# Optimization experiments

Hardware: AMD Instinct MI355X
Metric: run time of the kernel (lower is better)

## Reference

```python
"""One layer of a hybrid decoder trunk with parallel token-mixer branches and a Griffin-style gated merge.

Layer l (pre-norm residual):
  h  = RMSNorm(x)
  [q_a, k_a, v_a, q_r, k_r, v_r, g_r, z_a, z_r] = h @ W_in        (single combined input projection)
  A  = sliding-window GQA (window 128, QK-norm, NoPE, learned per-head sinks) over banded 128-blocks
  R  = chunkwise retention (multi-scale decay, xPos-style rotation, per-head RMS group norm, swish gate)
  m  = sigmoid(z_a) * (A @ W_branch_attn) + sigmoid(z_r) * (R @ W_branch_ret)
  x  = x + m @ W_out
  x  = x + SwiGLU(RMSNorm(x))
Inputs : x (BATCH, SEQ, D_MODEL) float32 plus per-layer parameters stacked on a leading DEPTH axis.
Output : (BATCH, SEQ, D_MODEL).
"""
import jax, jax.numpy as jnp
from jax import lax
import numpy as np

D_MODEL = 1024
BATCH = 8
SEQ = 8192
DEPTH = 1

EPS = 1e-6
HEAD_DIM = 64
N_Q_HEADS = D_MODEL // 64
N_KV_HEADS = max(1, N_Q_HEADS // 8)
GROUP = N_Q_HEADS // N_KV_HEADS
WINDOW = 128
BLOCK = 128
RET_HEADS = D_MODEL // 256
RET_QK_DIM = 256
RET_V_DIM = 512
RET_CHUNK = 128
RET_ROT_BASE = 10000.0
D_FF = ((-(-8 * D_MODEL // 3) + 255) // 256) * 256

ATT_Q = N_Q_HEADS * HEAD_DIM
ATT_KV = N_KV_HEADS * HEAD_DIM
RET_QK = RET_HEADS * RET_QK_DIM
RET_V = RET_HEADS * RET_V_DIM
IN_SPLITS = (ATT_Q, ATT_KV, ATT_KV, RET_QK, RET_QK, RET_V, RET_V, D_MODEL, D_MODEL)
D_IN = sum(IN_SPLITS)


def rmsnorm(x, gain):
    xf = x.astype(jnp.float32)
    xf = xf * lax.rsqrt(jnp.mean(xf * xf, axis=-1, keepdims=True) + EPS)
    return (xf * gain.astype(jnp.float32)).astype(x.dtype)


def rms_group_norm(x):
    xf = x.astype(jnp.float32)
    return xf * lax.rsqrt(jnp.mean(xf * xf, axis=-1, keepdims=True) + EPS)


def sliding_window_attention(q, k, v, q_gain, k_gain, sinks):
    """q: (B,S,HQ,hd); k,v: (B,S,HKV,hd); causal window of WINDOW tokens incl. self."""
    b, s, _, _ = q.shape
    nb = s // BLOCK
    q = rmsnorm(q, q_gain)
    k = rmsnorm(k, k_gain)
    qb = q.reshape(b, nb, BLOCK, N_KV_HEADS, GROUP, HEAD_DIM)
    kb = k.reshape(b, nb, BLOCK, N_KV_HEADS, HEAD_DIM)
    vb = v.reshape(b, nb, BLOCK, N_KV_HEADS, HEAD_DIM)
    pad = ((0, 0), (1, 0), (0, 0), (0, 0), (0, 0))
    k_band = jnp.concatenate([jnp.pad(kb, pad)[:, :-1], kb], axis=2)
    v_band = jnp.concatenate([jnp.pad(vb, pad)[:, :-1], vb], axis=2)
    scores = jnp.einsum('bnqkgd,bnskd->bnkgqs', qb, k_band).astype(jnp.float32) * (HEAD_DIM ** -0.5)
    blk = jnp.arange(nb)[:, None, None]
    q_pos = blk * BLOCK + jnp.arange(BLOCK)[None, :, None]
    k_pos = blk * BLOCK - BLOCK + jnp.arange(2 * BLOCK)[None, None, :]
    allowed = (k_pos <= q_pos) & (k_pos > q_pos - WINDOW) & (k_pos >= 0)
    scores = jnp.where(allowed[None, :, None, None], scores, -jnp.inf)
    sink = sinks.astype(jnp.float32).reshape(N_KV_HEADS, GROUP)[None, None, :, :, None, None]
    sink = jnp.broadcast_to(sink, scores.shape[:-1] + (1,))
    probs = jax.nn.softmax(jnp.concatenate([scores, sink], axis=-1), axis=-1)[..., :-1]
    out = jnp.einsum('bnkgqs,bnskd->bnqkgd', probs.astype(v.dtype), v_band)
    return out.reshape(b, s, N_Q_HEADS * HEAD_DIM)


def rotate_every_two(x):
    x1 = x[..., 0::2]
    x2 = x[..., 1::2]
    return jnp.stack((-x2, x1), axis=-1).reshape(x.shape)


def retention_chunkwise(q, k, v):
    """q,k: (B,S,H,dk); v: (B,S,H,dv). Chunkwise-recurrent retention with per-head decay gamma_h."""
    b, s, _, _ = q.shape
    n = s // RET_CHUNK
    q = q.astype(jnp.float32)
    k = k.astype(jnp.float32) * (RET_QK_DIM ** -0.5)
    v = v.astype(jnp.float32)
    pos = jnp.arange(s, dtype=jnp.float32)
    theta = 1.0 / (RET_ROT_BASE ** jnp.linspace(0.0, 1.0, RET_QK_DIM // 2, dtype=jnp.float32))
    ang = jnp.repeat(pos[:, None] * theta[None, :], 2, axis=-1)[None, :, None, :]
    cos, sin = jnp.cos(ang), jnp.sin(ang)
    q = q * cos + rotate_every_two(q) * sin
    k = k * cos + rotate_every_two(k) * sin
    log_gamma = jnp.log(1.0 - 2.0 ** (-5.0 - jnp.arange(RET_HEADS, dtype=jnp.float32)))
    i = jnp.arange(RET_CHUNK, dtype=jnp.float32)
    diff = i[:, None] - i[None, :]
    causal = diff >= 0
    decay_inner = jnp.where(causal[None], jnp.exp(jnp.where(causal, diff, 0.0)[None] * log_gamma[:, None, None]), 0.0)
    xi = jnp.exp((i + 1.0)[None, :] * log_gamma[:, None])
    zeta = jnp.exp((RET_CHUNK - 1.0 - i)[None, :] * log_gamma[:, None])
    gamma_chunk = jnp.exp(RET_CHUNK * log_gamma)

    def to_chunks(t):
        return t.reshape(b, n, RET_CHUNK, RET_HEADS, t.shape[-1]).transpose(1, 0, 3, 2, 4)

    def step(state, qkv):
        qc, kc, vc = qkv
        inner = jnp.einsum('bhid,bhjd->bhij', qc, kc) * decay_inner
        out = jnp.einsum('bhij,bhjv->bhiv', inner, vc)
        out = out + jnp.einsum('bhid,bhdv->bhiv', qc, state) * xi[None, :, :, None]
        state = gamma_chunk[None, :, None, None] * state + jnp.einsum('bhjd,bhjv->bhdv', kc * zeta[None, :, :, None], vc)
        return state, out

    state0 = jnp.zeros((b, RET_HEADS, RET_QK_DIM, RET_V_DIM), jnp.float32)
    _, out = lax.scan(step, state0, (to_chunks(q), to_chunks(k), to_chunks(v)))
    return out.transpose(1, 0, 3, 2, 4).reshape(b, s, RET_HEADS, RET_V_DIM)


def setup_inputs(seed: int = 0) -> dict:
    key = jax.random.key(seed)
    ks = jax.random.split(key, 14)
    L = DEPTH
    nrm = lambda k, shape, fan_in: jax.random.normal(k, shape, jnp.float32) * (fan_in ** -0.5)
    gain = lambda k, shape: 1.0 + 0.02 * jax.random.normal(k, shape, jnp.float32)
    return {
        "x": jax.random.normal(ks[0], (BATCH, SEQ, D_MODEL), jnp.float32),
        "norm_mix_gain": gain(ks[1], (L, D_MODEL)),
        "w_in": nrm(ks[2], (L, D_MODEL, D_IN), D_MODEL),
        "q_norm_gain": gain(ks[3], (L, HEAD_DIM)),
        "k_norm_gain": gain(ks[4], (L, HEAD_DIM)),
        "attn_sinks": 0.5 * jax.random.normal(ks[5], (L, N_Q_HEADS), jnp.float32),
        "w_branch_attn": nrm(ks[6], (L, ATT_Q, D_MODEL), ATT_Q),
        "w_branch_ret": nrm(ks[7], (L, RET_V, D_MODEL), RET_V),
        "w_out": nrm(ks[8], (L, D_MODEL, D_MODEL), D_MODEL),
        "norm_ffn_gain": gain(ks[9], (L, D_MODEL)),
        "w_ffn_gate": nrm(ks[10], (L, D_MODEL, D_FF), D_MODEL),
        "w_ffn_up": nrm(ks[11], (L, D_MODEL, D_FF), D_MODEL),
        "w_ffn_down": nrm(ks[12], (L, D_FF, D_MODEL), D_FF),
    }


def reference(x, norm_mix_gain, w_in, q_norm_gain, k_norm_gain, attn_sinks, w_branch_attn, w_branch_ret, w_out, norm_ffn_gain, w_ffn_gate, w_ffn_up, w_ffn_down):
    b, s, _ = x.shape
    split_points = list(np.cumsum(IN_SPLITS)[:-1])
    for l in range(DEPTH):
        h = rmsnorm(x, norm_mix_gain[l])
        proj = jnp.einsum('bsd,de->bse', h, w_in[l])
        q_a, k_a, v_a, q_r, k_r, v_r, g_r, z_a, z_r = jnp.split(proj, split_points, axis=-1)
        attn = sliding_window_attention(
            q_a.reshape(b, s, N_Q_HEADS, HEAD_DIM),
            k_a.reshape(b, s, N_KV_HEADS, HEAD_DIM),
            v_a.reshape(b, s, N_KV_HEADS, HEAD_DIM),
            q_norm_gain[l], k_norm_gain[l], attn_sinks[l])
        ret = retention_chunkwise(
            q_r.reshape(b, s, RET_HEADS, RET_QK_DIM),
            k_r.reshape(b, s, RET_HEADS, RET_QK_DIM),
            v_r.reshape(b, s, RET_HEADS, RET_V_DIM))
        ret = (jax.nn.silu(g_r.astype(jnp.float32)) * rms_group_norm(ret).reshape(b, s, RET_V)).astype(x.dtype)
        branch_a = jnp.einsum('bse,ed->bsd', attn, w_branch_attn[l])
        branch_r = jnp.einsum('bse,ed->bsd', ret, w_branch_ret[l])
        merged = jax.nn.sigmoid(z_a) * branch_a + jax.nn.sigmoid(z_r) * branch_r
        x = x + jnp.einsum('bsd,de->bse', merged, w_out[l])
        h = rmsnorm(x, norm_ffn_gain[l])
        gate = jnp.einsum('bsd,df->bsf', h, w_ffn_gate[l])
        up = jnp.einsum('bsd,df->bsf', h, w_ffn_up[l])
        x = x + jnp.einsum('bsf,fd->bsd', jax.nn.silu(gate) * up, w_ffn_down[l])
    return x
```

## Files before the change

### kernel.hip

```cpp
#include <hip/hip_runtime.h>
#include <hip/hip_cooperative_groups.h>
#include <cstdio>
#include <cstdint>
namespace cg = cooperative_groups;

#define LAS __attribute__((address_space(3)))
typedef unsigned short bf16_t;
typedef short bf16x8 __attribute__((ext_vector_type(8)));
typedef short s16x4 __attribute__((ext_vector_type(4)));
typedef float f32x4 __attribute__((ext_vector_type(4)));
typedef float f32x2 __attribute__((ext_vector_type(2)));
typedef unsigned u32x4 __attribute__((ext_vector_type(4)));
typedef unsigned u32x2 __attribute__((ext_vector_type(2)));
typedef __bf16 bf16x2_t __attribute__((ext_vector_type(2)));

constexpr int M_TOK = 65536, SEQ = 8192, DM = 1024, DIN = 9472, DFF = 2816;
constexpr int N_IN1 = 7424;
constexpr float EPS = 1e-6f;
constexpr float LOG2E = 1.4426950408889634f;

constexpr size_t MiB = 1u << 20;
constexpr size_t WS_QA = 0, WS_KVA = 128 * MiB, WS_QR = 160 * MiB, WS_KR = 288 * MiB, WS_VR = 416 * MiB, WS_GR = 672 * MiB;
constexpr size_t WS_WIN = 928 * MiB, WS_WBA = 947 * MiB, WS_WBR = 949 * MiB, WS_WOUT = 953 * MiB, WS_WGU = 955 * MiB, WS_WD = 966 * MiB;
constexpr size_t WS_SS = 972 * MiB, WS_SS2 = 973 * MiB, WS_END = 974 * MiB;
constexpr size_t WS_SZ = WS_QR, WS_X1 = WS_GR, WS_XN2 = WS_QA, WS_H = WS_QR;
constexpr size_t OUT_XN = 0, OUT_BA = 128 * MiB;

constexpr int LDS_BYTES = 135168;

__device__ __forceinline__ unsigned pkbf(float lo, float hi) { f32x2 v = {lo, hi}; bf16x2_t b = __builtin_convertvector(v, bf16x2_t); return __builtin_bit_cast(unsigned, b); }
__device__ __forceinline__ float bflo(unsigned u) { return __uint_as_float(u << 16); }
__device__ __forceinline__ float bfhi(unsigned u) { return __uint_as_float(u & 0xffff0000u); }
__device__ __forceinline__ float fexp2(float x) { return __builtin_amdgcn_exp2f(x); }
__device__ __forceinline__ float frcp(float x) { return __builtin_amdgcn_rcpf(x); }
__device__ __forceinline__ float sigmoidf_(float x) { return frcp(1.f + fexp2(-x * LOG2E)); }
__device__ __forceinline__ float siluf_(float x) { return x * sigmoidf_(x); }
__device__ __forceinline__ float wave_sum(float v) {
#pragma unroll
    for (int o = 1; o < 64; o <<= 1) v += __shfl_xor(v, o);
    return v;
}
__device__ __forceinline__ f32x4 mfma16(bf16x8 a, bf16x8 b, f32x4 c) { return __builtin_amdgcn_mfma_f32_16x16x32_bf16(a, b, c, 0, 0, 0); }
__device__ __forceinline__ s16x4 ldstr(LAS unsigned char* p) { return __builtin_bit_cast(s16x4, __builtin_amdgcn_ds_read_tr16_b64_v4i16((LAS s16x4*)p)); }
__device__ __forceinline__ bf16x8 cat8(s16x4 lo, s16x4 hi) { return (bf16x8){lo[0], lo[1], lo[2], lo[3], hi[0], hi[1], hi[2], hi[3]}; }
__device__ __forceinline__ bf16x8 ldsrow(LAS unsigned char* p) { return *(LAS bf16x8*)p; }

namespace pg8 {
constexpr int BM = 256, BK = 64, HALF = 128, HTB = HALF * BK * 2, STAGE_BYTES = 8 * HTB, NXCD = 8, WGM = 8;
__device__ __forceinline__ int lds_byte(int r, int c) { const int st = (r >> 4) * 2 + (c >> 5), rr = r & 15, cc = c & 31, ob = rr * 64 + cc * 2; return st * 1024 + (ob ^ (((ob >> 9) & 1) << 5)); }
__device__ __forceinline__ void stage_rc(int b, int& R, int& C) { const int st = b / 1024, sb = b % 1024, swz = sb ^ (((sb >> 9) & 1) << 5); R = (st >> 1) * 16 + swz / 64; C = (st & 1) * 32 + (swz % 64) / 2; }
__device__ __forceinline__ int perm32(int rho) { const int n = rho >> 4, i = rho & 15; return 8 * (i >> 2) + 4 * n + (i & 3); }

struct Unit { int pm, pn; };
struct Gemm { const bf16_t* A; const bf16_t* Bt; int lda, ldb, M, N, K; };

struct StaticOrder {
    int nM, nN, nwg, G, c;
    __device__ void init(int M, int N, int G_, int c_) { nM = M / BM; nN = N / BM; nwg = nM * nN; G = G_; c = c_; }
    __device__ bool next(int i, Unit& u) const {
        const long L = (long)i * G + c; if (L >= nwg) return false;
        int wgid = (int)L; { const int q = nwg / NXCD, r = nwg % NXCD, xcd = wgid % NXCD, off = wgid / NXCD; wgid = (xcd < r ? xcd * (q + 1) : r * (q + 1) + (xcd - r) * q) + off; }
        const int nig = WGM * nN, gid = wgid / nig, fm = gid * WGM, gsz = (nM - fm) < WGM ? (nM - fm) : WGM;
        u.pm = fm + ((wgid % nig) % gsz); u.pn = (wgid % nig) / gsz; return true;
    }
};

template <class Epi, class Sched>
__device__ __forceinline__ void gemm_phase(LAS unsigned char* lds, const Gemm g, const Sched& S, const Epi& E) {
    const int tid = threadIdx.x, wid = __builtin_amdgcn_readfirstlane(tid >> 6), lane = tid & 63, wr = wid >> 2, wc = wid & 3, fr = lane & 15, fq = lane >> 4;
    const int K = g.K, nt = K / BK;
    unsigned voffA[2], voffB[2];
#pragma unroll
    for (int i = 0; i < 2; ++i) { int R, C; stage_rc(tid * 16 + i * 8192, R, C); const int Rb = (R & ~31) + perm32(R & 31);
        voffA[i] = (unsigned)(R * g.lda + C) * 2u; voffB[i] = (unsigned)(Rb * g.ldb + C) * 2u; }
    const size_t kstep = (size_t)(BK * 2);
    const size_t hstepA = (size_t)HALF * g.lda * 2, hstepB = (size_t)HALF * g.ldb * 2;
    const size_t tstepA = 2 * hstepA, tstepB = 2 * hstepB;
    const unsigned ldsw = (unsigned)wid * 1024u;
    const int aoff = lds_byte(wr * 64 + fr, fq * 8), boff = lds_byte(wc * 32 + fr, fq * 8);
#define PG8_SA(b, h) (((b) * 2 + (h)) * HTB)
#define PG8_SB(b, h) ((4 + (b) * 2 + (h)) * HTB)
#define PG8_STAGE(bufoff, gbase, voff) do { _Pragma("unroll") for (int _i = 0; _i < 2; ++_i) \
        __builtin_amdgcn_global_load_lds((const unsigned*)((const char*)(gbase) + (voff)[_i]), (LAS unsigned*)(lds + (bufoff) + ldsw + _i * 8192), 16, 0, 0); } while (0)
#define PG8_LDA(dst, b, h) do { _Pragma("unroll") for (int m = 0; m < 4; ++m) _Pragma("unroll") for (int k = 0; k < 2; ++k) dst[m][k] = *(const LAS bf16x8*)(lds + PG8_SA(b, h) + aoff + m * 2048 + k * 1024); } while (0)
#define PG8_LDB(dst, b, h) do { _Pragma("unroll") for (int n = 0; n < 2; ++n) _Pragma("unroll") for (int k = 0; k < 2; ++k) dst[n][k] = *(const LAS bf16x8*)(lds + PG8_SB(b, h) + boff + n * 2048 + k * 1024); } while (0)
#define PG8_MMA(ai, bj, At, Bt) do { __builtin_amdgcn_s_setprio(1); _Pragma("unroll") for (int m = 0; m < 4; ++m) _Pragma("unroll") for (int n = 0; n < 2; ++n) _Pragma("unroll") for (int k = 0; k < 2; ++k) \
        acc[ai][bj][m][n] = __builtin_amdgcn_mfma_f32_16x16x32_bf16(Bt[n][k], At[m][k], acc[ai][bj][m][n], 0, 0, 0); __builtin_amdgcn_s_setprio(0); } while (0)
#define PG8_WAIT_V(n) asm volatile("s_waitcnt vmcnt(" #n ")" ::: "memory")
#define PG8_WAIT_L(n) asm volatile("s_waitcnt lgkmcnt(" #n ")" ::: "memory")
#define PG8_BAR __builtin_amdgcn_s_barrier()
#define PG8_SCHED __builtin_amdgcn_sched_barrier(0)
    Unit cur, nxt; int ui = 0;
    if (!S.next(0, cur)) return;
    f32x4 acc[2][2][4][2];
#pragma unroll
    for (int a = 0; a < 2; ++a)
#pragma unroll
        for (int b = 0; b < 2; ++b)
#pragma unroll
            for (int m = 0; m < 4; ++m)
#pragma unroll
                for (int n = 0; n < 2; ++n) acc[a][b][m][n] = (f32x4){0.f, 0.f, 0.f, 0.f};
    bf16x8 At[4][2], B0[2][2], B1[2][2];
    const char* cA = (const char*)g.A + (size_t)cur.pm * tstepA; const char* cB = (const char*)g.Bt + (size_t)cur.pn * tstepB;
    PG8_STAGE(PG8_SB(0, 0), cB, voffB); PG8_STAGE(PG8_SB(0, 1), cB + hstepB, voffB); PG8_STAGE(PG8_SA(0, 0), cA, voffA); PG8_STAGE(PG8_SA(0, 1), cA + hstepA, voffA);
    if (wr == 1) PG8_BAR;
    PG8_WAIT_V(2); PG8_BAR;
    PG8_STAGE(PG8_SB(1, 0), cB + kstep, voffB); PG8_STAGE(PG8_SA(1, 0), cA + kstep, voffA); PG8_STAGE(PG8_SB(1, 1), cB + hstepB + kstep, voffB);
    PG8_WAIT_V(6); PG8_BAR;
    for (;;) {
        const bool has_next = S.next(ui + 1, nxt);
        const char* nA = has_next ? (const char*)g.A + (size_t)nxt.pm * tstepA : cA; const char* nB = has_next ? (const char*)g.Bt + (size_t)nxt.pn * tstepB : cB;
        for (int t = 0; t < nt; t += 2) {
            const bool last = (t == nt - 2);
            const char* a1 = cA + (size_t)(t + 1) * kstep;
            const char* a2 = last ? nA : cA + (size_t)(t + 2) * kstep; const char* b2 = last ? nB : cB + (size_t)(t + 2) * kstep;
            const char* a3 = a2 + kstep; const char* b3 = b2 + kstep;
            PG8_LDB(B0, 0, 0); PG8_LDB(B1, 0, 1); PG8_SCHED; PG8_LDA(At, 0, 0); PG8_STAGE(PG8_SA(1, 1), a1 + hstepA, voffA);
            PG8_WAIT_V(8); PG8_WAIT_L(0); PG8_BAR; PG8_MMA(0, 0, At, B0); PG8_MMA(0, 1, At, B1); PG8_BAR; PG8_SCHED;
            PG8_LDA(At, 0, 1); PG8_STAGE(PG8_SB(0, 0), b2, voffB); PG8_STAGE(PG8_SB(0, 1), b2 + hstepB, voffB); PG8_STAGE(PG8_SA(0, 0), a2, voffA);
            PG8_WAIT_V(8); PG8_WAIT_L(0); PG8_BAR; PG8_MMA(1, 0, At, B0); PG8_MMA(1, 1, At, B1); PG8_BAR; PG8_SCHED;
            PG8_LDB(B0, 1, 0); PG8_LDB(B1, 1, 1); PG8_SCHED; PG8_LDA(At, 1, 0); PG8_STAGE(PG8_SA(0, 1), a2 + hstepA, voffA);
            PG8_WAIT_V(8); PG8_WAIT_L(0); PG8_BAR; PG8_MMA(0, 0, At, B0); PG8_MMA(0, 1, At, B1); PG8_BAR; PG8_SCHED;
            PG8_LDA(At, 1, 1); PG8_STAGE(PG8_SB(1, 0), b3, voffB); PG8_STAGE(PG8_SB(1, 1), b3 + hstepB, voffB); PG8_STAGE(PG8_SA(1, 0), a3, voffA);
            PG8_WAIT_V(8); PG8_WAIT_L(0); PG8_BAR; PG8_MMA(1, 0, At, B0); PG8_MMA(1, 1, At, B1); PG8_BAR; PG8_SCHED;
        }
        if (wr == 0) PG8_BAR;
        E(acc, cur, wr, wc, fr, fq);
        if (!has_next) break;
#pragma unroll
        for (int a = 0; a < 2; ++a)
#pragma unroll
            for (int b = 0; b < 2; ++b)
#pragma unroll
                for (int m = 0; m < 4; ++m)
#pragma unroll
                    for (int n = 0; n < 2; ++n) acc[a][b][m][n] = (f32x4){0.f, 0.f, 0.f, 0.f};
        cur = nxt; cA = nA; cB = nB; ++ui;
        if (wr == 1) PG8_BAR;
    }
    PG8_WAIT_V(0);
    PG8_BAR;
#undef PG8_SA
#undef PG8_SB
#undef PG8_STAGE
#undef PG8_LDA
#undef PG8_LDB
#undef PG8_MMA
#undef PG8_WAIT_V
#undef PG8_WAIT_L
#undef PG8_BAR
#undef PG8_SCHED
}
}
using pg8::Unit;
typedef const f32x4 (&AccRef)[2][2][4][2];

__device__ __forceinline__ void st8bf(bf16_t* p, const float* o) { u32x4 w; w.x = pkbf(o[0], o[1]); w.y = pkbf(o[2], o[3]); w.z = pkbf(o[4], o[5]); w.w = pkbf(o[6], o[7]); *(u32x4*)p = w; }
__device__ __forceinline__ void ld8bf(const bf16_t* p, float* o) { const u32x4 w = *(const u32x4*)p; o[0] = bflo(w.x); o[1] = bfhi(w.x); o[2] = bflo(w.y); o[3] = bfhi(w.y); o[4] = bflo(w.z); o[5] = bfhi(w.z); o[6] = bflo(w.w); o[7] = bfhi(w.w); }

struct EpiIn {
    bf16_t *QA, *KVA, *QR, *KR, *VR, *GR;
    __device__ __forceinline__ void operator()(AccRef acc, const Unit& u, int wr, int wc, int fr, int fq) const {
        const int pn = u.pn; bf16_t* base; int ld, c0, mode = 0;
        if (pn < 4) { base = QA; ld = 1024; c0 = pn * 256; }
        else if (pn == 4) { base = KVA; ld = 256; c0 = 0; }
        else if (pn < 9) { base = QR; ld = 1024; c0 = (pn - 5) * 256; mode = 1; }
        else if (pn < 13) { base = KR; ld = 1024; c0 = (pn - 9) * 256; mode = 2; }
        else if (pn < 21) { base = VR; ld = 2048; c0 = (pn - 13) * 256; }
        else { base = GR; ld = 2048; c0 = (pn - 21) * 256; mode = 3; }
        const int row0 = u.pm * 256 + wr * 64 + fr, cl = c0 + wc * 32 + 8 * fq;
        if (mode == 1 || mode == 2) {
            const float sc = (mode == 2) ? 0.0625f : 1.f;
            float th[2][4];
#pragma unroll
            for (int bj = 0; bj < 2; ++bj)
#pragma unroll
                for (int pp = 0; pp < 4; ++pp) { const int pi = 64 * bj + 16 * wc + 4 * fq + pp; th[bj][pp] = fexp2(-(float)pi * (13.287712379549449f / 127.0f)) * 0.15915494309189535f; }
#pragma unroll
            for (int ai = 0; ai < 2; ++ai)
#pragma unroll
                for (int m = 0; m < 4; ++m) { const int row = row0 + ai * 128 + m * 16; const float pos = (float)(row & (SEQ - 1));
#pragma unroll
                    for (int bj = 0; bj < 2; ++bj) { const f32x4 v0 = acc[ai][bj][m][0], v1 = acc[ai][bj][m][1];
                        const float x[8] = {v0[0], v0[1], v0[2], v0[3], v1[0], v1[1], v1[2], v1[3]}; float o[8];
#pragma unroll
                        for (int pp = 0; pp < 4; ++pp) { const float hi = pos * th[bj][pp], lo = __builtin_fmaf(pos, th[bj][pp], -hi); const float rv = __builtin_amdgcn_fractf(hi) + lo;
                            const float s = __builtin_amdgcn_sinf(rv), c = __builtin_amdgcn_cosf(rv);
                            o[2 * pp] = (x[2 * pp] * c - x[2 * pp + 1] * s) * sc; o[2 * pp + 1] = (x[2 * pp + 1] * c + x[2 * pp] * s) * sc; }
                        st8bf(base + (size_t)row * ld + cl + bj * 128, o); } }
        } else {
#pragma unroll
            for (int ai = 0; ai < 2; ++ai)
#pragma unroll
                for (int m = 0; m < 4; ++m) { const int row = row0 + ai * 128 + m * 16;
#pragma unroll
                    for (int bj = 0; bj < 2; ++bj) { const f32x4 v0 = acc[ai][bj][m][0], v1 = acc[ai][bj][m][1];
                        float o[8] = {v0[0], v0[1], v0[2], v0[3], v1[0], v1[1], v1[2], v1[3]};
                        if (mode == 3) {
#pragma unroll
                            for (int e = 0; e < 8; ++e) o[e] = siluf_(o[e]); }
                        st8bf(base + (size_t)row * ld + cl + bj * 128, o); } }
        }
    }
};
template <int ACT> struct EpiBf {
    bf16_t* O; int ld;
    __device__ __forceinline__ void operator()(AccRef acc, const Unit& u, int wr, int wc, int fr, int fq) const {
        const int row0 = u.pm * 256 + wr * 64 + fr, cl = u.pn * 256 + wc * 32 + 8 * fq;
#pragma unroll
        for (int ai = 0; ai < 2; ++ai)
#pragma unroll
            for (int m = 0; m < 4; ++m) { const int row = row0 + ai * 128 + m * 16;
#pragma unroll
                for (int bj = 0; bj < 2; ++bj) { const f32x4 v0 = acc[ai][bj][m][0], v1 = acc[ai][bj][m][1];
                    float o[8] = {v0[0], v0[1], v0[2], v0[3], v1[0], v1[1], v1[2], v1[3]};
                    if (ACT == 1) {
#pragma unroll
                        for (int e = 0; e < 8; ++e) o[e] = sigmoidf_(o[e]); }
                    st8bf(O + (size_t)row * ld + cl + bj * 128, o); } }
    }
};
struct EpiMerge {
    const bf16_t* SZ; bf16_t* BA;
    __device__ __forceinline__ void operator()(AccRef acc, const Unit& u, int wr, int wc, int fr, int fq) const {
        const int row0 = u.pm * 256 + wr * 64 + fr, cl = u.pn * 256 + wc * 32 + 8 * fq;
#pragma unroll
        for (int ai = 0; ai < 2; ++ai)
#pragma unroll
            for (int m = 0; m < 4; ++m) { const int row = row0 + ai * 128 + m * 16;
#pragma unroll
                for (int bj = 0; bj < 2; ++bj) { const f32x4 v0 = acc[ai][bj][m][0], v1 = acc[ai][bj][m][1];
                    const float x[8] = {v0[0], v0[1], v0[2], v0[3], v1[0], v1[1], v1[2], v1[3]};
                    float sa[8], sr[8], ba[8], o[8]; const int c = cl + bj * 128;
                    ld8bf(SZ + (size_t)row * 2048 + c, sa); ld8bf(SZ + (size_t)row * 2048 + 1024 + c, sr); ld8bf(BA + (size_t)row * 1024 + c, ba);
#pragma unroll
                    for (int e = 0; e < 8; ++e) o[e] = sa[e] * ba[e] + sr[e] * x[e];
                    st8bf(BA + (size_t)row * 1024 + c, o); } }
    }
};
struct EpiOut {
    const float* X; const float* G2; float* X1; bf16_t* XN2; float* SS2;
    __device__ __forceinline__ void operator()(AccRef acc, const Unit& u, int wr, int wc, int fr, int fq) const {
        const int row0 = u.pm * 256 + wr * 64 + fr, cl = u.pn * 256 + wc * 32 + 8 * fq;
        f32x4 gg[2][2];
#pragma unroll
        for (int bj = 0; bj < 2; ++bj) { gg[bj][0] = *(const f32x4*)(G2 + cl + bj * 128); gg[bj][1] = *(const f32x4*)(G2 + cl + bj * 128 + 4); }
#pragma unroll
        for (int ai = 0; ai < 2; ++ai)
#pragma unroll
            for (int m = 0; m < 4; ++m) { const int row = row0 + ai * 128 + m * 16; float ss = 0.f;
#pragma unroll
                for (int bj = 0; bj < 2; ++bj) { const size_t off = (size_t)row * 1024 + cl + bj * 128;
                    const f32x4 a0 = *(const f32x4*)(X + off) + acc[ai][bj][m][0], a1 = *(const f32x4*)(X + off + 4) + acc[ai][bj][m][1];
                    *(f32x4*)(X1 + off) = a0; *(f32x4*)(X1 + off + 4) = a1;
                    ss += (a0[0] * a0[0] + a0[1] * a0[1]) + (a0[2] * a0[2] + a0[3] * a0[3]) + (a1[0] * a1[0] + a1[1] * a1[1]) + (a1[2] * a1[2] + a1[3] * a1[3]);
                    const f32x4 b0 = a0 * gg[bj][0], b1 = a1 * gg[bj][1];
                    const float o[8] = {b0[0], b0[1], b0[2], b0[3], b1[0], b1[1], b1[2], b1[3]};
                    st8bf(XN2 + off, o); }
                ss += __shfl_xor(ss, 16); ss += __shfl_xor(ss, 32);
                if (fq == 0) atomicAdd(SS2 + row, ss); }
    }
};
struct EpiGU {
    const float* SS2; bf16_t* H;
    __device__ __forceinline__ void operator()(AccRef acc, const Unit& u, int wr, int wc, int fr, int fq) const {
        const int row0 = u.pm * 256 + wr * 64 + fr, cl = u.pn * 128 + wc * 32 + 8 * fq;
#pragma unroll
        for (int ai = 0; ai < 2; ++ai)
#pragma unroll
            for (int m = 0; m < 4; ++m) { const int row = row0 + ai * 128 + m * 16;
                const float rstd = 1.0f / sqrtf(SS2[row] * (1.0f / 1024.0f) + EPS);
                const f32x4 g0 = acc[ai][0][m][0] * rstd, g1 = acc[ai][0][m][1] * rstd, u0 = acc[ai][1][m][0] * rstd, u1 = acc[ai][1][m][1] * rstd;
                const float gv[8] = {g0[0], g0[1], g0[2], g0[3], g1[0], g1[1], g1[2], g1[3]}, uv[8] = {u0[0], u0[1], u0[2], u0[3], u1[0], u1[1], u1[2], u1[3]}; float o[8];
#pragma unroll
                for (int e = 0; e < 8; ++e) o[e] = siluf_(gv[e]) * uv[e];
                st8bf(H + (size_t)row * DFF + cl, o); }
    }
};
struct EpiDown {
    const float* X1; float* OUT;
    __device__ __forceinline__ void operator()(AccRef acc, const Unit& u, int wr, int wc, int fr, int fq) const {
        const int row0 = u.pm * 256 + wr * 64 + fr, cl = u.pn * 256 + wc * 32 + 8 * fq;
#pragma unroll
        for (int ai = 0; ai < 2; ++ai)
#pragma unroll
            for (int m = 0; m < 4; ++m) { const int row = row0 + ai * 128 + m * 16;
#pragma unroll
                for (int bj = 0; bj < 2; ++bj) { const size_t off = (size_t)row * 1024 + cl + bj * 128;
                    *(f32x4*)(OUT + off) = *(const f32x4*)(X1 + off) + acc[ai][bj][m][0]; *(f32x4*)(OUT + off + 4) = *(const f32x4*)(X1 + off + 4) + acc[ai][bj][m][1]; } }
    }
// ... 34 lines not shown
    f32x4 qga[2][2];
#pragma unroll
    for (int kk = 0; kk < 2; ++kk) { qga[kk][0] = *(const f32x4*)(qg + 32 * kk + 8 * g); qga[kk][1] = *(const f32x4*)(qg + 32 * kk + 8 * g + 4); }
    for (int sb = 0; sb < 8; ++sb) {
        const int i = 16 * sb + li; const size_t tok = (size_t)b * SEQ + 128 * n + i;
        bf16_t* qp = QA + tok * 1024 + head * 64 + 8 * g;
        const u32x4 q0 = *(const u32x4*)qp, q1 = *(const u32x4*)(qp + 32);
        float f0[8] = {bflo(q0.x), bfhi(q0.x), bflo(q0.y), bfhi(q0.y), bflo(q0.z), bfhi(q0.z), bflo(q0.w), bfhi(q0.w)};
        float f1[8] = {bflo(q1.x), bfhi(q1.x), bflo(q1.y), bfhi(q1.y), bflo(q1.z), bfhi(q1.z), bflo(q1.w), bfhi(q1.w)};
        float ss = 0.f;
#pragma unroll
        for (int e = 0; e < 8; ++e) ss += f0[e] * f0[e] + f1[e] * f1[e];
        ss += __shfl_xor(ss, 16); ss += __shfl_xor(ss, 32);
        const float qs = (1.0f / sqrtf(ss * (1.0f / 64.0f) + EPS)) * (0.125f * LOG2E);
        bf16x8 Qf[2];
        { u32x4 t; t.x = pkbf(f0[0] * qs * qga[0][0][0], f0[1] * qs * qga[0][0][1]); t.y = pkbf(f0[2] * qs * qga[0][0][2], f0[3] * qs * qga[0][0][3]);
          t.z = pkbf(f0[4] * qs * qga[0][1][0], f0[5] * qs * qga[0][1][1]); t.w = pkbf(f0[6] * qs * qga[0][1][2], f0[7] * qs * qga[0][1][3]); Qf[0] = __builtin_bit_cast(bf16x8, t); }
        { u32x4 t; t.x = pkbf(f1[0] * qs * qga[1][0][0], f1[1] * qs * qga[1][0][1]); t.y = pkbf(f1[2] * qs * qga[1][0][2], f1[3] * qs * qga[1][0][3]);
          t.z = pkbf(f1[4] * qs * qga[1][1][0], f1[5] * qs * qga[1][1][1]); t.w = pkbf(f1[6] * qs * qga[1][1][2], f1[7] * qs * qga[1][1][3]); Qf[1] = __builtin_bit_cast(bf16x8, t); }
        const int t0 = sb < 6 ? sb : 6;
        f32x4 sc[10];
#pragma unroll
        for (int tt = 0; tt < 10; ++tt) { LAS unsigned char* kp = Kb + (16 * (t0 + tt) + li) * 144 + 16 * g;
            f32x4 a = (f32x4){0.f, 0.f, 0.f, 0.f}; a = mfma16(ldsrow(kp), Qf[0], a); a = mfma16(ldsrow(kp + 64), Qf[1], a); sc[tt] = a; }
        float mx = sink2;
#pragma unroll
        for (int tt = 0; tt < 10; ++tt)
#pragma unroll
            for (int jj = 0; jj < 4; ++jj) { const int s = 16 * (t0 + tt) + 4 * g + jj; const bool ok = (s > i) && (s <= i + 128) && ((n > 0) || (s >= 128));
                const float v = ok ? sc[tt][jj] : -INFINITY; sc[tt][jj] = v; mx = fmaxf(mx, v); }
        mx = fmaxf(mx, __shfl_xor(mx, 16)); mx = fmaxf(mx, __shfl_xor(mx, 32));
        float l = 0.f;
#pragma unroll
        for (int tt = 0; tt < 10; ++tt)
#pragma unroll
            for (int jj = 0; jj < 4; ++jj) { const float p = fexp2(sc[tt][jj] - mx); sc[tt][jj] = p; l += p; }
        l += __shfl_xor(l, 16); l += __shfl_xor(l, 32); l += fexp2(sink2 - mx);
        const float inv = 1.0f / l;
        bf16x8 Pb[5];
#pragma unroll
        for (int k2 = 0; k2 < 5; ++k2) { u32x4 t; t.x = pkbf(sc[2 * k2][0], sc[2 * k2][1]); t.y = pkbf(sc[2 * k2][2], sc[2 * k2][3]); t.z = pkbf(sc[2 * k2 + 1][0], sc[2 * k2 + 1][1]); t.w = pkbf(sc[2 * k2 + 1][2], sc[2 * k2 + 1][3]); Pb[k2] = __builtin_bit_cast(bf16x8, t); }
#pragma unroll
        for (int dt = 0; dt < 4; ++dt) { f32x4 o = (f32x4){0.f, 0.f, 0.f, 0.f};
#pragma unroll
            for (int k2 = 0; k2 < 5; ++k2) { LAS unsigned char* vp = Vb + (16 * (t0 + 2 * k2) + 4 * g + q4) * 144 + (16 * dt + 4 * p4) * 2;
                o = mfma16(cat8(ldstr(vp), ldstr(vp + 16 * 144)), Pb[k2], o); }
            u32x2 wv; wv.x = pkbf(o[0] * inv, o[1] * inv); wv.y = pkbf(o[2] * inv, o[3] * inv);
            *(u32x2*)(QA + tok * 1024 + head * 64 + 16 * dt + 4 * g) = wv; }
    }
    __syncthreads();
}

constexpr int RK_STRIDE = 528, RV_STRIDE = 144, R_KOFF = 0, R_VOFF = 128 * RK_STRIDE, R_SOFF = R_VOFF + 128 * RV_STRIDE;
__device__ __forceinline__ void ret_unit(LAS unsigned char* lds, const bf16_t* QR, const bf16_t* KR, bf16_t* VR, float* SS, int b, int h, int vs, int tid) {
    const int lane = tid & 63, w = __builtin_amdgcn_readfirstlane(tid >> 6), g = lane >> 4, li = lane & 15, q4 = li >> 2, p4 = li & 3;
    LAS unsigned char* Kl = lds + R_KOFF; LAS unsigned char* Vl = lds + R_VOFF; LAS unsigned char* Sl = lds + R_SOFF;
    const float lg = log2f(1.0f - exp2f(-5.0f - (float)h));
    const int irow = 16 * w + li;
    const float rho = fexp2((float)(irow - 127) * lg), xi = fexp2((float)(irow + 1) * lg), g128 = fexp2(128.0f * lg);
    const float zeta0 = fexp2((float)(127 - (tid >> 3)) * lg), zeta1 = fexp2((float)(127 - 64 - (tid >> 3)) * lg);
    for (int id = tid; id < 64 * RK_STRIDE / 16; id += 512) *(LAS u32x4*)(Sl + id * 16) = (u32x4){0u, 0u, 0u, 0u};
    f32x4 S[2][4];
#pragma unroll
    for (int a = 0; a < 2; ++a)
#pragma unroll
        for (int v = 0; v < 4; ++v) S[a][v] = (f32x4){0.f, 0.f, 0.f, 0.f};
    u32x4 kreg[8], vreg[2]; bf16x8 Qf[8];
#define RET_LOAD_KV(cc) do { const size_t t0_ = (size_t)b * SEQ + 128 * (cc); \
        _Pragma("unroll") for (int it = 0; it < 8; ++it) { const int id = tid + 512 * it, row = id >> 5, part = id & 31; kreg[it] = *(const u32x4*)(KR + (t0_ + row) * 1024 + h * 256 + part * 8); } \
        _Pragma("unroll") for (int it = 0; it < 2; ++it) { const int id = tid + 512 * it, row = id >> 3, part = id & 7; vreg[it] = *(const u32x4*)(VR + (t0_ + row) * 2048 + h * 512 + vs * 64 + part * 8); } } while (0)
#define RET_LOAD_Q(cc) do { const size_t t0_ = (size_t)b * SEQ + 128 * (cc); \
        _Pragma("unroll") for (int kk = 0; kk < 8; ++kk) Qf[kk] = *(const bf16x8*)(QR + (t0_ + irow) * 1024 + h * 256 + 32 * kk + 8 * g); } while (0)
    RET_LOAD_KV(0); RET_LOAD_Q(0);
    for (int c = 0; c < 64; ++c) {
        const size_t tok0 = (size_t)b * SEQ + 128 * c;
        __syncthreads();
#pragma unroll
        for (int it = 0; it < 8; ++it) { const int id = tid + 512 * it, row = id >> 5, part = id & 31; *(LAS u32x4*)(Kl + row * RK_STRIDE + part * 16) = kreg[it]; }
#pragma unroll
        for (int it = 0; it < 2; ++it) { const int id = tid + 512 * it, row = id >> 3, part = id & 7; const float z = it ? zeta1 : zeta0; const u32x4 v = vreg[it];
            u32x4 o; o.x = pkbf(bflo(v.x) * z, bfhi(v.x) * z); o.y = pkbf(bflo(v.y) * z, bfhi(v.y) * z); o.z = pkbf(bflo(v.z) * z, bfhi(v.z) * z); o.w = pkbf(bflo(v.w) * z, bfhi(v.w) * z);
            *(LAS u32x4*)(Vl + row * RV_STRIDE + part * 16) = o; }
        __syncthreads();
        if (c + 1 < 64) RET_LOAD_KV(c + 1);
        f32x4 P[8];
#pragma unroll
        for (int t = 0; t < 8; ++t) { P[t] = (f32x4){0.f, 0.f, 0.f, 0.f};
            if (t <= w) { LAS unsigned char* kp = Kl + (16 * t + li) * RK_STRIDE + 16 * g;
#pragma unroll
                for (int kk = 0; kk < 8; ++kk) P[t] = mfma16(ldsrow(kp + 64 * kk), Qf[kk], P[t]);
                if (t == w) {
#pragma unroll
                    for (int jj = 0; jj < 4; ++jj) if (4 * g + jj > li) P[t][jj] = 0.f; } } }
        bf16x8 Pb[4];
#pragma unroll
        for (int k2 = 0; k2 < 4; ++k2) { u32x4 t; t.x = pkbf(P[2 * k2][0], P[2 * k2][1]); t.y = pkbf(P[2 * k2][2], P[2 * k2][3]); t.z = pkbf(P[2 * k2 + 1][0], P[2 * k2 + 1][1]); t.w = pkbf(P[2 * k2 + 1][2], P[2 * k2 + 1][3]); Pb[k2] = __builtin_bit_cast(bf16x8, t); }
        float ssq = 0.f;
#pragma unroll
        for (int vt = 0; vt < 4; ++vt) { f32x4 a1 = (f32x4){0.f, 0.f, 0.f, 0.f}, a2 = (f32x4){0.f, 0.f, 0.f, 0.f};
#pragma unroll
            for (int k2 = 0; k2 < 4; ++k2) if (2 * k2 <= w) { LAS unsigned char* vp = Vl + (32 * k2 + 4 * g + q4) * RV_STRIDE + (16 * vt + 4 * p4) * 2;
                a1 = mfma16(cat8(ldstr(vp), ldstr(vp + 16 * RV_STRIDE)), Pb[k2], a1); }
            LAS unsigned char* sp = Sl + (16 * vt + li) * RK_STRIDE + 16 * g;
#pragma unroll
            for (int kk = 0; kk < 8; ++kk) a2 = mfma16(ldsrow(sp + 64 * kk), Qf[kk], a2);
            const f32x4 o = a1 * rho + a2 * xi;
            ssq += (o[0] * o[0] + o[1] * o[1]) + (o[2] * o[2] + o[3] * o[3]);
            u32x2 wv; wv.x = pkbf(o[0], o[1]); wv.y = pkbf(o[2], o[3]);
            *(u32x2*)(VR + (tok0 + irow) * 2048 + h * 512 + vs * 64 + 16 * vt + 4 * g) = wv; }
        ssq += __shfl_xor(ssq, 16); ssq += __shfl_xor(ssq, 32);
        if (g == 0) atomicAdd(SS + (tok0 + irow) * 4 + h, ssq);
        if (c + 1 < 64) RET_LOAD_Q(c + 1);
        __syncthreads();
#pragma unroll
        for (int a = 0; a < 2; ++a)
#pragma unroll
            for (int v = 0; v < 4; ++v) S[a][v] = S[a][v] * g128;
#pragma unroll
        for (int kk = 0; kk < 4; ++kk) { bf16x8 Af[2], Bf[4];
#pragma unroll
            for (int a = 0; a < 2; ++a) { LAS unsigned char* kp = Kl + (32 * kk + 8 * g + q4) * RK_STRIDE + (16 * (2 * w + a) + 4 * p4) * 2; Af[a] = cat8(ldstr(kp), ldstr(kp + 4 * RK_STRIDE)); }
#pragma unroll
            for (int v = 0; v < 4; ++v) { LAS unsigned char* vp = Vl + (32 * kk + 8 * g + q4) * RV_STRIDE + (16 * v + 4 * p4) * 2; Bf[v] = cat8(ldstr(vp), ldstr(vp + 4 * RV_STRIDE)); }
#pragma unroll
            for (int a = 0; a < 2; ++a)
#pragma unroll
                for (int v = 0; v < 4; ++v) S[a][v] = mfma16(Af[a], Bf[v], S[a][v]); }
#pragma unroll
        for (int a = 0; a < 2; ++a)
#pragma unroll
            for (int v = 0; v < 4; ++v) { u32x2 wv; wv.x = pkbf(S[a][v][0], S[a][v][1]); wv.y = pkbf(S[a][v][2], S[a][v][3]);
                *(LAS u32x2*)(Sl + (16 * v + li) * RK_STRIDE + (16 * (2 * w + a) + 4 * g) * 2) = wv; }
    }
    __syncthreads();
}

struct Args { const float* in[13]; float* out; unsigned char* ws; int ph_lo, ph_hi, coop, pad; };

__global__ void __launch_bounds__(512, 2) fwd_kernel(Args a) {
    extern __shared__ __attribute__((aligned(16))) unsigned char lds_raw[];
    LAS unsigned char* lds = (LAS unsigned char*)lds_raw;
    cg::grid_group grid = cg::this_grid();
    const int tid = threadIdx.x, lane = tid & 63, wave = __builtin_amdgcn_readfirstlane(tid >> 6);
    const int G = gridDim.x, bid = blockIdx.x;
    const int gw = bid * 8 + wave, NGW = G * 8;
    unsigned char* ws = a.ws;
    const float* x = a.in[0];
    bf16_t* QA = (bf16_t*)(ws + WS_QA); bf16_t* KVA = (bf16_t*)(ws + WS_KVA); bf16_t* QR = (bf16_t*)(ws + WS_QR); bf16_t* KR = (bf16_t*)(ws + WS_KR);
    bf16_t* VR = (bf16_t*)(ws + WS_VR); bf16_t* GR = (bf16_t*)(ws + WS_GR);
    bf16_t* WIN = (bf16_t*)(ws + WS_WIN); bf16_t* WBA = (bf16_t*)(ws + WS_WBA); bf16_t* WBR = (bf16_t*)(ws + WS_WBR); bf16_t* WOUT = (bf16_t*)(ws + WS_WOUT);
    bf16_t* WGU = (bf16_t*)(ws + WS_WGU); bf16_t* WD = (bf16_t*)(ws + WS_WD);
    float* SS = (float*)(ws + WS_SS); float* SS2 = (float*)(ws + WS_SS2);
    bf16_t* SZ = (bf16_t*)(ws + WS_SZ); float* X1 = (float*)(ws + WS_X1); bf16_t* XN2 = (bf16_t*)(ws + WS_XN2); bf16_t* H = (bf16_t*)(ws + WS_H);
    bf16_t* XN = (bf16_t*)((unsigned char*)a.out + OUT_XN); bf16_t* BA = (bf16_t*)((unsigned char*)a.out + OUT_BA);
    const int lo = a.ph_lo, hi = a.ph_hi;
#define IN(k) (lo <= (k) && (k) < hi)
#define SEAM(k) do { if (a.coop && IN(k) && IN((k) + 1)) grid.sync(); } while (0)

    if (IN(0)) {
        LAS float* scr = (LAS float*)(lds + wave * 16384);
        constexpr int I_IN = 16 * (DIN / 32), I_BA = 16 * 32, I_BR = 32 * 32, I_OUT = 16 * 32, I_G = 16 * (DFF / 32), I_D = (DFF / 64) * 32;
        constexpr int NITEMS = I_IN + I_BA + I_BR + I_OUT + 2 * I_G + I_D;
        for (int it = gw; it < NITEMS; it += NGW) {
            int r = it;
            if (r < I_IN) { const int nb = DIN / 32, kb = r / nb, n0 = 32 * (r % nb); transpose_item(a.in[2], DIN, WIN, 1024, 64 * kb, n0, n0, scr, lane); continue; } r -= I_IN;
            if (r < I_BA) { const int kb = r / 32, n0 = 32 * (r % 32); transpose_item(a.in[6], 1024, WBA, 1024, 64 * kb, n0, n0, scr, lane); continue; } r -= I_BA;
            if (r < I_BR) { const int kb = r / 32, n0 = 32 * (r % 32); transpose_item(a.in[7], 1024, WBR, 2048, 64 * kb, n0, n0, scr, lane); continue; } r -= I_BR;
            if (r < I_OUT) { const int kb = r / 32, n0 = 32 * (r % 32); transpose_item(a.in[8], 1024, WOUT, 1024, 64 * kb, n0, n0, scr, lane); continue; } r -= I_OUT;
            if (r < I_G) { const int nb = DFF / 32, kb = r / nb, n0 = 32 * (r % nb); transpose_item(a.in[10], DFF, WGU, 1024, 64 * kb, n0, 256 * (n0 >> 7) + (n0 & 127), scr, lane); continue; } r -= I_G;
            if (r < I_G) { const int nb = DFF / 32, kb = r / nb, n0 = 32 * (r % nb); transpose_item(a.in[11], DFF, WGU, 1024, 64 * kb, n0, 256 * (n0 >> 7) + 128 + (n0 & 127), scr, lane); continue; } r -= I_G;
            { const int kb = r / 32, n0 = 32 * (r % 32); transpose_item(a.in[12], 1024, WD, DFF, 64 * kb, n0, n0, scr, lane); }
        }
        const float* g1 = a.in[1];
        f32x4 gv[4];
#pragma unroll
        for (int j = 0; j < 4; ++j) gv[j] = *(const f32x4*)(g1 + 4 * lane + 256 * j);
        for (int m = gw; m < M_TOK; m += NGW) {
            const f32x4* xr = (const f32x4*)(x + (size_t)m * DM) + lane; f32x4 v[4]; float s = 0.f;
#pragma unroll
            for (int j = 0; j < 4; ++j) { v[j] = xr[64 * j]; s += (v[j][0] * v[j][0] + v[j][1] * v[j][1]) + (v[j][2] * v[j][2] + v[j][3] * v[j][3]); }
            const float rstd = 1.0f / sqrtf(wave_sum(s) * (1.0f / DM) + EPS);
            u32x2* o8 = (u32x2*)(XN + (size_t)m * DM) + lane;
#pragma unroll
            for (int j = 0; j < 4; ++j) { const f32x4 t = v[j] * rstd * gv[j]; u32x2 wv; wv.x = pkbf(t[0], t[1]); wv.y = pkbf(t[2], t[3]); o8[64 * j] = wv; }
        }
        for (int i = bid * 512 + tid; i < M_TOK * 4 / 4; i += G * 512) ((f32x4*)SS)[i] = (f32x4){0.f, 0.f, 0.f, 0.f};
        for (int i = bid * 512 + tid; i < M_TOK / 4; i += G * 512) ((f32x4*)SS2)[i] = (f32x4){0.f, 0.f, 0.f, 0.f};
        __syncthreads();
    }
    SEAM(0);
    if (IN(1)) {
        pg8::Gemm g{XN, WIN, 1024, 1024, M_TOK, N_IN1, 1024}; pg8::StaticOrder S; S.init(M_TOK, N_IN1, G, bid);
        EpiIn E{QA, KVA, QR, KR, VR, GR};
        pg8::gemm_phase(lds, g, S, E);
    }
    SEAM(1);
    if (IN(2)) {
        for (int u = bid; u < 256; u += G) { const int xcd = u & 7, idx = u >> 3, bh = xcd * 4 + (idx >> 3), vs = idx & 7; ret_unit(lds, QR, KR, VR, SS, bh >> 2, bh & 3, vs, tid); }
        for (int u = bid; u < 1024; u += G) attn_unit(lds, QA, KVA, a.in[3], a.in[4], a.in[5], u >> 7, (u >> 1) & 63, u & 1, tid);
    }
    SEAM(2);
    if (IN(3)) {
        for (size_t id = (size_t)bid * 512 + tid; id < (size_t)M_TOK * 256; id += (size_t)G * 512) { const size_t row = id >> 8; const int c8 = (int)(id & 255), h = c8 >> 6;
            const float rstd = 1.0f / sqrtf(SS[row * 4 + h] * (1.0f / 512.0f) + EPS);
            float r[8], gs[8], o[8]; ld8bf(VR + id * 8, r); ld8bf(GR + id * 8, gs);
#pragma unroll
            for (int e = 0; e < 8; ++e) o[e] = r[e] * gs[e] * rstd;
            st8bf(VR + id * 8, o); }
        { pg8::Gemm g{XN, WIN + (size_t)N_IN1 * 1024, 1024, 1024, M_TOK, 2048, 1024}; pg8::StaticOrder S; S.init(M_TOK, 2048, G, bid); EpiBf<1> E{SZ, 2048}; pg8::gemm_phase(lds, g, S, E); }
        { pg8::Gemm g{QA, WBA, 1024, 1024, M_TOK, 1024, 1024}; pg8::StaticOrder S; S.init(M_TOK, 1024, G, bid); EpiBf<0> E{BA, 1024}; pg8::gemm_phase(lds, g, S, E); }
    }
    SEAM(3);
    if (IN(4)) {
        pg8::Gemm g{VR, WBR, 2048, 2048, M_TOK, 1024, 2048}; pg8::StaticOrder S; S.init(M_TOK, 1024, G, bid); EpiMerge E{SZ, BA}; pg8::gemm_phase(lds, g, S, E);
    }
    SEAM(4);
    if (IN(5)) {
        pg8::Gemm g{BA, WOUT, 1024, 1024, M_TOK, 1024, 1024}; pg8::StaticOrder S; S.init(M_TOK, 1024, G, bid); EpiOut E{x, a.in[9], X1, XN2, SS2}; pg8::gemm_phase(lds, g, S, E);
    }
    SEAM(5);
    if (IN(6)) {
        pg8::Gemm g{XN2, WGU, 1024, 1024, M_TOK, 2 * DFF, 1024}; pg8::StaticOrder S; S.init(M_TOK, 2 * DFF, G, bid); EpiGU E{SS2, H}; pg8::gemm_phase(lds, g, S, E);
    }
    SEAM(6);
    if (IN(7)) {
        pg8::Gemm g{H, WD, DFF, DFF, M_TOK, 1024, DFF}; pg8::StaticOrder S; S.init(M_TOK, 1024, G, bid); EpiDown E{X1, a.out}; pg8::gemm_phase(lds, g, S, E);
    }
#undef IN
#undef SEAM
}

#ifndef MK_COOP
#define MK_COOP 1
#endif
extern "C" void kernel_launch(void* const* d_in, const int* in_sizes, int n_in, void* d_out, int out_size, void* d_ws, size_t ws_size, hipStream_t stream) {
    static int grid = 0;
    if (grid == 0) {
        if (n_in != 13 || in_sizes[0] != M_TOK * DM || out_size != M_TOK * DM || ws_size < WS_END) { fprintf(stderr, "kernel_launch: unexpected shapes (n_in %d, in0 %d, out %d, ws %zu)\n", n_in, n_in > 0 ? in_sizes[0] : -1, out_size, ws_size); grid = -1; return; }
        int dev = 0, cus = 0, per_cu = 0;
        hipGetDevice(&dev); hipDeviceGetAttribute(&cus, hipDeviceAttributeMultiprocessorCount, dev);
        if (hipFuncSetAttribute((const void*)fwd_kernel, hipFuncAttributeMaxDynamicSharedMemorySize, LDS_BYTES) != hipSuccess) { fprintf(stderr, "kernel_launch: hipFuncSetAttribute failed\n"); grid = -1; return; }
        if (hipOccupancyMaxActiveBlocksPerMultiprocessor(&per_cu, (const void*)fwd_kernel, 512, LDS_BYTES) != hipSuccess || per_cu < 1) { fprintf(stderr, "kernel_launch: occupancy query says %d\n", per_cu); per_cu = 1; }
        (void)hipGetLastError();
        grid = cus * per_cu; if (grid > 256) grid = 256;
        fprintf(stderr, "kernel_launch: grid %d (cus %d, per_cu %d)\n", grid, cus, per_cu);
    }
    if (grid < 0) return;
    Args a{};
    for (int i = 0; i < 13; ++i) a.in[i] = (const float*)d_in[i];
    a.out = (float*)d_out; a.ws = (unsigned char*)d_ws;
#if MK_COOP
    a.ph_lo = 0; a.ph_hi = 8; a.coop = 1; a.pad = 0;
    void* args[] = {&a};
    hipError_t e = hipLaunchCooperativeKernel((const void*)fwd_kernel, dim3(grid), dim3(512), args, LDS_BYTES, stream);
    if (e != hipSuccess) fprintf(stderr, "cooperative launch failed: %s (grid %d)\n", hipGetErrorString(e), grid);
#else
    for (int p = 0; p < 8; ++p) { a.ph_lo = p; a.ph_hi = p + 1; a.coop = 0; a.pad = 0; hipLaunchKernelGGL(fwd_kernel, dim3(grid), dim3(512), LDS_BYTES, stream, a); }
#endif
}
```

Measured before the change: 3.879 ms.

## Fuse retention gate into ret_unit and fold group-norm rstd into branch GEMM

The separate elementwise pass that re-read VR and GR to apply the swish gate and per-head RMS group norm is removed. The gate multiply now happens inside the retention kernel before VR is written. The per-row, per-head rstd is applied inside the WBR GEMM: accumulators are rescaled every 512-wide K segment (one retention head) by ratios of rsqrt values taken from an LDS table. This saves a full read-modify-write pass over a 256 MB bf16 tensor, at the cost of extra LDS table writes, scaling multiplies in the GEMM loop, and slightly different rounding.

```diff
diff --git a/kernel.hip b/kernel.hip
--- a/kernel.hip
+++ b/kernel.hip
@@ -65,8 +65,8 @@
     }
 };
 
-template <class Epi, class Sched>
-__device__ __forceinline__ void gemm_phase(LAS unsigned char* lds, const Gemm g, const Sched& S, const Epi& E) {
+template <class Epi, class Sched, bool HOOK = false>
+__device__ __forceinline__ void gemm_phase(LAS unsigned char* lds, const Gemm g, const Sched& S, const Epi& E, const float* hookSS = nullptr) {
     const int tid = threadIdx.x, wid = __builtin_amdgcn_readfirstlane(tid >> 6), lane = tid & 63, wr = wid >> 2, wc = wid & 3, fr = lane & 15, fq = lane >> 4;
     const int K = g.K, nt = K / BK;
     unsigned voffA[2], voffB[2];
@@ -90,6 +90,10 @@
 #define PG8_WAIT_L(n) asm volatile("s_waitcnt lgkmcnt(" #n ")" ::: "memory")
 #define PG8_BAR __builtin_amdgcn_s_barrier()
 #define PG8_SCHED __builtin_amdgcn_sched_barrier(0)
+#define PG8_HOOK(idx) do { const LAS float* tab = (const LAS float*)(lds + STAGE_BYTES) + (idx) * 256 + wr * 64 + fr; \
+                _Pragma("unroll") for (int ai = 0; ai < 2; ++ai) _Pragma("unroll") for (int m = 0; m < 4; ++m) { const float f = tab[ai * 128 + m * 16]; \
+                    _Pragma("unroll") for (int bj = 0; bj < 2; ++bj) _Pragma("unroll") for (int n = 0; n < 2; ++n) acc[ai][bj][m][n] = acc[ai][bj][m][n] * f; \
+                    asm volatile("" ::: "memory"); } } while (0)
     Unit cur, nxt; int ui = 0;
     if (!S.next(0, cur)) return;
     f32x4 acc[2][2][4][2];
@@ -109,9 +113,18 @@
     PG8_STAGE(PG8_SB(1, 0), cB + kstep, voffB); PG8_STAGE(PG8_SA(1, 0), cA + kstep, voffA); PG8_STAGE(PG8_SB(1, 1), cB + hstepB + kstep, voffB);
     PG8_WAIT_V(6); PG8_BAR;
     for (;;) {
+        if constexpr (HOOK) { if (tid >= 256) {
+                const int tr_ = tid - 256;
+                const f32x4 sv = *(const f32x4*)(hookSS + ((size_t)cur.pm * 256 + tr_) * 4);
+                const float m0 = sv[0] * (1.0f / 512.0f) + EPS, m1 = sv[1] * (1.0f / 512.0f) + EPS, m2 = sv[2] * (1.0f / 512.0f) + EPS, m3 = sv[3] * (1.0f / 512.0f) + EPS;
+                LAS float* tab = (LAS float*)(lds + STAGE_BYTES);
+                tab[tr_] = sqrtf(m1 / m0); tab[256 + tr_] = sqrtf(m2 / m1); tab[512 + tr_] = sqrtf(m3 / m2); tab[768 + tr_] = 1.0f / sqrtf(m3); } }
         const bool has_next = S.next(ui + 1, nxt);
         const char* nA = has_next ? (const char*)g.A + (size_t)nxt.pm * tstepA : cA; const char* nB = has_next ? (const char*)g.Bt + (size_t)nxt.pn * tstepB : cB;
-        for (int t = 0; t < nt; t += 2) {
+        for (int ts = 0; ts < nt; ts += (HOOK ? 8 : nt)) {
+        const int te = HOOK ? ts + 8 : nt;
+        if constexpr (HOOK) { if (ts != 0) PG8_HOOK((ts >> 3) - 1); }
+        for (int t = ts; t < te; t += 2) {
             const bool last = (t == nt - 2);
             const char* a1 = cA + (size_t)(t + 1) * kstep;
             const char* a2 = last ? nA : cA + (size_t)(t + 2) * kstep; const char* b2 = last ? nB : cB + (size_t)(t + 2) * kstep;
@@ -125,7 +138,9 @@
             PG8_LDA(At, 1, 1); PG8_STAGE(PG8_SB(1, 0), b3, voffB); PG8_STAGE(PG8_SB(1, 1), b3 + hstepB, voffB); PG8_STAGE(PG8_SA(1, 0), a3, voffA);
             PG8_WAIT_V(8); PG8_WAIT_L(0); PG8_BAR; PG8_MMA(1, 0, At, B0); PG8_MMA(1, 1, At, B1); PG8_BAR; PG8_SCHED;
         }
+        }
         if (wr == 0) PG8_BAR;
+        if constexpr (HOOK) PG8_HOOK(3);
         E(acc, cur, wr, wc, fr, fq);
         if (!has_next) break;
 #pragma unroll
@@ -151,6 +166,7 @@
 #undef PG8_WAIT_L
 #undef PG8_BAR
 #undef PG8_SCHED
+#undef PG8_HOOK
 }
 }
 using pg8::Unit;
@@ -236,7 +252,8 @@
                     ld8bf(SZ + (size_t)row * 2048 + c, sa); ld8bf(SZ + (size_t)row * 2048 + 1024 + c, sr); ld8bf(BA + (size_t)row * 1024 + c, ba);
 #pragma unroll
                     for (int e = 0; e < 8; ++e) o[e] = sa[e] * ba[e] + sr[e] * x[e];
-                    st8bf(BA + (size_t)row * 1024 + c, o); } }
+                    st8bf(BA + (size_t)row * 1024 + c, o); }
+                asm volatile("" ::: "memory"); }
     }
 };
 struct EpiOut {
@@ -377,7 +394,7 @@
 }
 
 constexpr int RK_STRIDE = 528, RV_STRIDE = 144, R_KOFF = 0, R_VOFF = 128 * RK_STRIDE, R_SOFF = R_VOFF + 128 * RV_STRIDE;
-__device__ __forceinline__ void ret_unit(LAS unsigned char* lds, const bf16_t* QR, const bf16_t* KR, bf16_t* VR, float* SS, int b, int h, int vs, int tid) {
+__device__ __forceinline__ void ret_unit(LAS unsigned char* lds, const bf16_t* QR, const bf16_t* KR, bf16_t* VR, const bf16_t* GR, float* SS, int b, int h, int vs, int tid) {
     const int lane = tid & 63, w = __builtin_amdgcn_readfirstlane(tid >> 6), g = lane >> 4, li = lane & 15, q4 = li >> 2, p4 = li & 3;
     LAS unsigned char* Kl = lds + R_KOFF; LAS unsigned char* Vl = lds + R_VOFF; LAS unsigned char* Sl = lds + R_SOFF;
     const float lg = log2f(1.0f - exp2f(-5.0f - (float)h));
@@ -390,10 +407,12 @@
     for (int a = 0; a < 2; ++a)
 #pragma unroll
         for (int v = 0; v < 4; ++v) S[a][v] = (f32x4){0.f, 0.f, 0.f, 0.f};
-    u32x4 kreg[8], vreg[2]; bf16x8 Qf[8];
+    u32x4 kreg[8], vreg[2]; u32x2 greg[4]; bf16x8 Qf[8];
 #define RET_LOAD_KV(cc) do { const size_t t0_ = (size_t)b * SEQ + 128 * (cc); \
         _Pragma("unroll") for (int it = 0; it < 8; ++it) { const int id = tid + 512 * it, row = id >> 5, part = id & 31; kreg[it] = *(const u32x4*)(KR + (t0_ + row) * 1024 + h * 256 + part * 8); } \
         _Pragma("unroll") for (int it = 0; it < 2; ++it) { const int id = tid + 512 * it, row = id >> 3, part = id & 7; vreg[it] = *(const u32x4*)(VR + (t0_ + row) * 2048 + h * 512 + vs * 64 + part * 8); } } while (0)
+#define RET_LOAD_G(cc) do { const size_t t0_ = (size_t)b * SEQ + 128 * (cc); \
+        _Pragma("unroll") for (int vt = 0; vt < 4; ++vt) greg[vt] = *(const u32x2*)(GR + (t0_ + irow) * 2048 + h * 512 + vs * 64 + 16 * vt + 4 * g); } while (0)
 #define RET_LOAD_Q(cc) do { const size_t t0_ = (size_t)b * SEQ + 128 * (cc); \
         _Pragma("unroll") for (int kk = 0; kk < 8; ++kk) Qf[kk] = *(const bf16x8*)(QR + (t0_ + irow) * 1024 + h * 256 + 32 * kk + 8 * g); } while (0)
     RET_LOAD_KV(0); RET_LOAD_Q(0);
@@ -407,6 +426,7 @@
             u32x4 o; o.x = pkbf(bflo(v.x) * z, bfhi(v.x) * z); o.y = pkbf(bflo(v.y) * z, bfhi(v.y) * z); o.z = pkbf(bflo(v.z) * z, bfhi(v.z) * z); o.w = pkbf(bflo(v.w) * z, bfhi(v.w) * z);
             *(LAS u32x4*)(Vl + row * RV_STRIDE + part * 16) = o; }
         __syncthreads();
+        RET_LOAD_G(c);
         if (c + 1 < 64) RET_LOAD_KV(c + 1);
         f32x4 P[8];
 #pragma unroll
@@ -431,7 +451,8 @@
             for (int kk = 0; kk < 8; ++kk) a2 = mfma16(ldsrow(sp + 64 * kk), Qf[kk], a2);
             const f32x4 o = a1 * rho + a2 * xi;
             ssq += (o[0] * o[0] + o[1] * o[1]) + (o[2] * o[2] + o[3] * o[3]);
-            u32x2 wv; wv.x = pkbf(o[0], o[1]); wv.y = pkbf(o[2], o[3]);
+            const u32x2 gq = greg[vt];
+            u32x2 wv; wv.x = pkbf(o[0] * bflo(gq.x), o[1] * bfhi(gq.x)); wv.y = pkbf(o[2] * bflo(gq.y), o[3] * bfhi(gq.y));
             *(u32x2*)(VR + (tok0 + irow) * 2048 + h * 512 + vs * 64 + 16 * vt + 4 * g) = wv; }
         ssq += __shfl_xor(ssq, 16); ssq += __shfl_xor(ssq, 32);
         if (g == 0) atomicAdd(SS + (tok0 + irow) * 4 + h, ssq);
@@ -521,23 +542,17 @@
     }
     SEAM(1);
     if (IN(2)) {
-        for (int u = bid; u < 256; u += G) { const int xcd = u & 7, idx = u >> 3, bh = xcd * 4 + (idx >> 3), vs = idx & 7; ret_unit(lds, QR, KR, VR, SS, bh >> 2, bh & 3, vs, tid); }
+        for (int u = bid; u < 256; u += G) { const int xcd = u & 7, idx = u >> 3, bh = xcd * 4 + (idx >> 3), vs = idx & 7; ret_unit(lds, QR, KR, VR, GR, SS, bh >> 2, bh & 3, vs, tid); }
         for (int u = bid; u < 1024; u += G) attn_unit(lds, QA, KVA, a.in[3], a.in[4], a.in[5], u >> 7, (u >> 1) & 63, u & 1, tid);
     }
     SEAM(2);
     if (IN(3)) {
-        for (size_t id = (size_t)bid * 512 + tid; id < (size_t)M_TOK * 256; id += (size_t)G * 512) { const size_t row = id >> 8; const int c8 = (int)(id & 255), h = c8 >> 6;
-            const float rstd = 1.0f / sqrtf(SS[row * 4 + h] * (1.0f / 512.0f) + EPS);
-            float r[8], gs[8], o[8]; ld8bf(VR + id * 8, r); ld8bf(GR + id * 8, gs);
-#pragma unroll
-            for (int e = 0; e < 8; ++e) o[e] = r[e] * gs[e] * rstd;
-            st8bf(VR + id * 8, o); }
         { pg8::Gemm g{XN, WIN + (size_t)N_IN1 * 1024, 1024, 1024, M_TOK, 2048, 1024}; pg8::StaticOrder S; S.init(M_TOK, 2048, G, bid); EpiBf<1> E{SZ, 2048}; pg8::gemm_phase(lds, g, S, E); }
         { pg8::Gemm g{QA, WBA, 1024, 1024, M_TOK, 1024, 1024}; pg8::StaticOrder S; S.init(M_TOK, 1024, G, bid); EpiBf<0> E{BA, 1024}; pg8::gemm_phase(lds, g, S, E); }
     }
     SEAM(3);
     if (IN(4)) {
-        pg8::Gemm g{VR, WBR, 2048, 2048, M_TOK, 1024, 2048}; pg8::StaticOrder S; S.init(M_TOK, 1024, G, bid); EpiMerge E{SZ, BA}; pg8::gemm_phase(lds, g, S, E);
+        pg8::Gemm g{VR, WBR, 2048, 2048, M_TOK, 1024, 2048}; pg8::StaticOrder S; S.init(M_TOK, 1024, G, bid); EpiMerge E{SZ, BA}; pg8::gemm_phase<EpiMerge, pg8::StaticOrder, true>(lds, g, S, E, SS);
     }
     SEAM(4);
     if (IN(5)) {
```

New measurement: 3.812 ms. No clear change (-1.7%).
